# Optimization experiments

Hardware: AMD Instinct MI355X
Metric: run time of the kernel (lower is better)

The kernel has to match this reference:

```python
import math
import jax, jax.numpy as jnp
from jax import lax


D_MODEL = 1024
BATCH = 4
SEQ = 4096
DEPTH = 2

GRID_W = 64
CTX_LEN = 256
N_DIFF_HEADS = 6
DIFF_HEAD_DIM = 64
DIFF_V_DIM = 2 * DIFF_HEAD_DIM
N_FOURIER_GROUPS = 4
FOURIER_GROUP_DIM = 64
ATTN_QK_W = N_DIFF_HEADS * 2 * DIFF_HEAD_DIM
ATTN_V_W = N_DIFF_HEADS * DIFF_V_DIM
FOURIER_W = N_FOURIER_GROUPS * FOURIER_GROUP_DIM
EVEN_IN_W = 2 * ATTN_QK_W + ATTN_V_W + FOURIER_W
EVEN_MIX_W = ATTN_V_W + FOURIER_W
CONV_K = 3
N_EXPERTS = 16
EC_CAPACITY_FACTOR = 2
D_EXPERT = 1024
ROPE_BASE = 10000.0
Q_BLOCK = 128
EPS = 1e-6
N_EVEN = (DEPTH + 1) // 2
N_ODD = DEPTH // 2


def rmsnorm(x, g):
    xf = x.astype(jnp.float32)
    y = xf * lax.rsqrt(jnp.mean(xf * xf, axis=-1, keepdims=True) + EPS)
    return (y * g.astype(jnp.float32)).astype(x.dtype)


def modulate(x, g, shift, scale):
    return rmsnorm(x, g) * (1 + scale) + shift


def ada_params(cond, w_ada, b_ada):
    m = jax.nn.silu(cond) @ w_ada + b_ada
    return jnp.split(m[..., None, :], 6, axis=-1)


def axial_rope(n, dtype):
    rows = n // GRID_W
    r = jnp.repeat(jnp.arange(rows, dtype=jnp.float32), GRID_W)
    col = jnp.tile(jnp.arange(GRID_W, dtype=jnp.float32), rows)
    n_freq = DIFF_HEAD_DIM // 4
    inv = ROPE_BASE ** (-jnp.arange(n_freq, dtype=jnp.float32) / n_freq)
    ar = r[:, None] * inv
    ac = col[:, None] * inv
    ang = jnp.concatenate([ar, ar, ac, ac], axis=-1)
    return jnp.cos(ang).astype(dtype), jnp.sin(ang).astype(dtype)


def apply_rope(x, cos, sin):
    x1, x2, x3, x4 = jnp.split(x, 4, axis=-1)
    rot = jnp.concatenate([-x2, x1, -x4, x3], axis=-1)
    return x * cos[None, :, None, None, :] + rot * sin[None, :, None, None, :]


def qk_heads(t):
    return t.reshape(t.shape[0], t.shape[1], N_DIFF_HEADS, 2, DIFF_HEAD_DIM)


def v_heads(t):
    return t.reshape(t.shape[0], t.shape[1], N_DIFF_HEADS, DIFF_V_DIM)


def diff_attend(q, k, v, lam):
    s = jnp.einsum('bqhmd,bkhmd->bhmqk', q, k).astype(jnp.float32)
    p = jax.nn.softmax(s, axis=-1)
    a = p[:, :, 0] - lam * p[:, :, 1]
    return jnp.einsum('bhqk,bkhe->bqhe', a.astype(v.dtype), v)


def blocked_diff_attend(q, k, v, lam):
    b, n = q.shape[0], q.shape[1]
    qb = q.reshape(b, n // Q_BLOCK, Q_BLOCK, N_DIFF_HEADS, 2, DIFF_HEAD_DIM).swapaxes(0, 1)
    out = lax.map(lambda qq: diff_attend(qq, k, v, lam), qb)
    return out.swapaxes(0, 1).reshape(b, n, N_DIFF_HEADS, DIFF_V_DIM)


def fourier_mix(f):
    b, n = f.shape[0], f.shape[1]
    fg = f.reshape(b, n, N_FOURIER_GROUPS, FOURIER_GROUP_DIM).astype(jnp.float32)
    y = jnp.fft.fft2(fg, axes=(1, 3), norm='ortho').real
    return y.reshape(b, n, FOURIER_W).astype(f.dtype)


def merge_even(att, f, subln, lam_init, w_out):
    b, n = att.shape[0], att.shape[1]
    att = rmsnorm(att, subln) * (1.0 - lam_init)
    o = jnp.concatenate([att.reshape(b, n, ATTN_V_W), fourier_mix(f)], axis=-1)
    return o @ w_out


def even_mixer(h, hc, w_in, q_norm, k_norm, lam, subln, w_out, lam_init, cos, sin, ctx_out):
    scale = DIFF_HEAD_DIM ** -0.5
    cuts = [ATTN_QK_W, 2 * ATTN_QK_W, 2 * ATTN_QK_W + ATTN_V_W]
    q, k, v, f = jnp.split(h @ w_in, cuts, axis=-1)
    q = apply_rope(rmsnorm(qk_heads(q), q_norm), cos, sin) * scale
    k = apply_rope(rmsnorm(qk_heads(k), k_norm), cos, sin)
    qc = None
    fc = None
    if ctx_out:
        qc, kc, vc, fc = jnp.split(hc @ w_in, cuts, axis=-1)
    else:
        kc, vc = jnp.split(hc @ w_in[:, ATTN_QK_W:2 * ATTN_QK_W + ATTN_V_W], [ATTN_QK_W], axis=-1)
    kc = rmsnorm(qk_heads(kc), k_norm)
    vc = v_heads(vc)
    keys = jnp.concatenate([k, kc], axis=1)
    vals = jnp.concatenate([v_heads(v), vc], axis=1)
    y = merge_even(blocked_diff_attend(q, keys, vals, lam), f, subln, lam_init, w_out)
    yc = None
    if ctx_out:
        qc = rmsnorm(qk_heads(qc), q_norm) * scale
        yc = merge_even(diff_attend(qc, kc, vc, lam), fc, subln, lam_init, w_out)
    return y, yc


def shortconv(z, w):
    zp = jnp.pad(z, ((0, 0), (1, 1), (0, 0)))
    return w[0] * zp[:, :-2] + w[1] * zp[:, 1:-1] + w[2] * zp[:, 2:]


def odd_mixer(h, w_in, conv_w, w_out):
    bg, cg, u = jnp.split(h @ w_in, 3, axis=-1)
    return (bg * shortconv(cg * u, conv_w)) @ w_out


def ec_moe(h, w_router, w_gate, w_up, w_down):
    b, n, d = h.shape
    cap = EC_CAPACITY_FACTOR * n // N_EXPERTS
    aff = jax.nn.softmax(h.astype(jnp.float32) @ w_router.astype(jnp.float32), axis=-1)
    g, idx = lax.top_k(aff.swapaxes(1, 2), cap)
    xs = jax.vmap(lambda hb, ib: hb[ib])(h, idx)
    a = jax.nn.silu(jnp.einsum('becd,edf->becf', xs, w_gate)) * jnp.einsum('becd,edf->becf', xs, w_up)
    y = jnp.einsum('becf,efd->becd', a, w_down) * g[..., None].astype(h.dtype)
    return jax.vmap(lambda yb, ib: jnp.zeros((n, d), yb.dtype).at[ib.reshape(-1)].add(yb.reshape(-1, d)))(y, idx)


def setup_inputs(seed: int = 0) -> dict:
    key = jax.random.key(seed)
    ks = jax.random.split(key, 24)

    def nrm(k, shape, s):
        return jax.random.normal(k, shape, jnp.float32) * s

    D = D_MODEL
    return {
        'x': nrm(ks[0], (BATCH, SEQ, D), 1.0),
        'c': nrm(ks[1], (BATCH, D), 1.0),
        'ctx': nrm(ks[2], (BATCH, CTX_LEN, D), 1.0),
        'c_ctx': nrm(ks[3], (D,), 1.0),
        'ada_w': nrm(ks[4], (DEPTH, D, 6 * D), 0.5 * D ** -0.5),
        'ada_b': nrm(ks[5], (DEPTH, 6 * D), 0.02),
        'norm_mix': 1.0 + nrm(ks[6], (DEPTH, D), 0.02),
        'norm_ffn': 1.0 + nrm(ks[7], (DEPTH, D), 0.02),
        'attn_w_in': nrm(ks[8], (N_EVEN, D, EVEN_IN_W), D ** -0.5),
        'attn_q_norm': 1.0 + nrm(ks[9], (N_EVEN, DIFF_HEAD_DIM), 0.02),
        'attn_k_norm': 1.0 + nrm(ks[10], (N_EVEN, DIFF_HEAD_DIM), 0.02),
        'lam_q1': nrm(ks[11], (N_EVEN, DIFF_HEAD_DIM), 0.1),
        'lam_k1': nrm(ks[12], (N_EVEN, DIFF_HEAD_DIM), 0.1),
        'lam_q2': nrm(ks[13], (N_EVEN, DIFF_HEAD_DIM), 0.1),
        'lam_k2': nrm(ks[14], (N_EVEN, DIFF_HEAD_DIM), 0.1),
        'attn_subln': 1.0 + nrm(ks[15], (N_EVEN, DIFF_V_DIM), 0.02),
        'attn_w_out': nrm(ks[16], (N_EVEN, EVEN_MIX_W, D), EVEN_MIX_W ** -0.5),
        'conv_w_in': nrm(ks[17], (N_ODD, D, 3 * D), D ** -0.5),
        'conv_w': nrm(ks[18], (N_ODD, CONV_K, D), CONV_K ** -0.5),
        'conv_w_out': nrm(ks[19], (N_ODD, D, D), D ** -0.5),
        'router_w': nrm(ks[20], (DEPTH, D, N_EXPERTS), D ** -0.5),
        'moe_w_gate': nrm(ks[21], (DEPTH, N_EXPERTS, D, D_EXPERT), D ** -0.5),
        'moe_w_up': nrm(ks[22], (DEPTH, N_EXPERTS, D, D_EXPERT), D ** -0.5),
        'moe_w_down': nrm(ks[23], (DEPTH, N_EXPERTS, D_EXPERT, D), D_EXPERT ** -0.5),
    }


def reference(x, c, ctx, c_ctx, ada_w, ada_b, norm_mix, norm_ffn,
              attn_w_in, attn_q_norm, attn_k_norm, lam_q1, lam_k1, lam_q2, lam_k2,
              attn_subln, attn_w_out, conv_w_in, conv_w, conv_w_out,
              router_w, moe_w_gate, moe_w_up, moe_w_down):
    cos, sin = axial_rope(x.shape[1], x.dtype)
    xc = ctx
    for l in range(DEPTH):
        ctx_out = any(j % 2 == 0 for j in range(l + 1, DEPTH))
        ctx_in = (l % 2 == 0) or ctx_out
        sh_m, sc_m, g_m, sh_f, sc_f, g_f = ada_params(c, ada_w[l], ada_b[l])
        h = modulate(x, norm_mix[l], sh_m, sc_m)
        hc = None
        cg_m = cg_f = csh_f = csc_f = None
        if ctx_in:
            csh_m, csc_m, cg_m, csh_f, csc_f, cg_f = ada_params(c_ctx, ada_w[l], ada_b[l])
            hc = modulate(xc, norm_mix[l], csh_m, csc_m)
        if l % 2 == 0:
            e = l // 2
            lam_init = 0.8 - 0.6 * math.exp(-0.3 * l)
            lam = (jnp.exp(jnp.sum(lam_q1[e].astype(jnp.float32) * lam_k1[e].astype(jnp.float32)))
                   - jnp.exp(jnp.sum(lam_q2[e].astype(jnp.float32) * lam_k2[e].astype(jnp.float32)))
                   + lam_init)
            y, yc = even_mixer(h, hc, attn_w_in[e], attn_q_norm[e], attn_k_norm[e], lam,
                               attn_subln[e], attn_w_out[e], lam_init, cos, sin, ctx_out)
        else:
            o = l // 2
            y = odd_mixer(h, conv_w_in[o], conv_w[o], conv_w_out[o])
            yc = odd_mixer(hc, conv_w_in[o], conv_w[o], conv_w_out[o]) if ctx_out else None
        x = x + g_m * y
        x = x + g_f * ec_moe(modulate(x, norm_ffn[l], sh_f, sc_f),
                             router_w[l], moe_w_gate[l], moe_w_up[l], moe_w_down[l])
        if ctx_out:
            xc = xc + cg_m * yc
            xc = xc + cg_f * ec_moe(modulate(xc, norm_ffn[l], csh_f, csc_f),
                                    router_w[l], moe_w_gate[l], moe_w_up[l], moe_w_down[l])
    return x
```

## Files before the change

kernel.hip:

```cpp
#include <hip/hip_runtime.h>
#include <hip/hip_cooperative_groups.h>
#include <cstdio>
#include <cstdint>
namespace cg = cooperative_groups;

#ifndef SINGLE_LAUNCH
#define SINGLE_LAUNCH 1
#endif

typedef unsigned short bf16_t;
typedef short bf16x8 __attribute__((ext_vector_type(8)));
typedef float f32x4 __attribute__((ext_vector_type(4)));
typedef unsigned u32x4 __attribute__((ext_vector_type(4)));
typedef unsigned u32x2 __attribute__((ext_vector_type(2)));

#define NTHREADS 512
#define EPSV 1e-6f
#define NPHASES 18
#ifndef DBG_OUTK
#define DBG_OUTK 1024
#endif
#ifndef DBG_REP7
#define DBG_REP7 1
#endif
// ... 210 lines not shown
  }
}

__device__ void p0_fold(const Params& P, char* lds, int u) {
  const int tid = otid();
  float* tab = (float*)lds;
  float* wl = (float*)(lds + 256);
  const int k0 = u * 8;
  if (tid < 64) tab[tid] = cospif((float)tid * (1.f / 32.f));
  {
    const int r = tid >> 6, c4 = (tid & 63) * 4;
    *(f32x4*)(wl + r * 256 + c4) = *(const f32x4*)(P.attn_w_in + (size_t)(k0 + r) * 2560 + 2304 + c4);
  }
  __syncthreads();
  const int col = tid & 255, kh = tid >> 8, g = col >> 6, cp = col & 63;
  float sa[4] = {0.f, 0.f, 0.f, 0.f}, sb[4] = {0.f, 0.f, 0.f, 0.f};
#pragma unroll 4
  for (int c = 0; c < 64; ++c) {
    const int ph = (c * cp) & 63;
    const float tc = tab[ph], ts = tab[(ph + 48) & 63];
#pragma unroll
    for (int j = 0; j < 4; ++j) { const float w = wl[(kh * 4 + j) * 256 + g * 64 + c]; sa[j] += w * tc; sb[j] += w * ts; }
  }
  u32x2 wa, wb;
  wa.x = pk_bf16(sa[0], sa[1]); wa.y = pk_bf16(sa[2], sa[3]); wb.x = pk_bf16(sb[0], sb[1]); wb.y = pk_bf16(sb[2], sb[3]);
  *(u32x2*)(P.wt_in0 + (size_t)(2304 + col) * 1024 + k0 + kh * 4) = wa;
  *(u32x2*)(P.wt_in0 + (size_t)(2560 + col) * 1024 + k0 + kh * 4) = wb;
}

__device__ void p0_rope(const Params& P) {
  for (int i = threadIdx.x; i < 1024; i += NTHREADS) {
    const int pos = i >> 4, j = i & 15;
    const float inv = powf(10000.f, -(float)j / 16.f);
    const float ang = (float)pos * inv;
    P.rope[i] = cosf(ang);
    P.rope[1024 + i] = sinf(ang);
  }
}

#define CVT_SMALL 464
#define CVT_GU_PER 128
#define CVT_D_PER 64
#define CVT_MOE_PER_LAYER (16 * (CVT_GU_PER + CVT_D_PER))
__device__ __forceinline__ void cvt_decode(const Params& P, int t, int tid, const float*& sp, int& ld, bf16_t*& dp) {
  const float *p0, *p1;
  bf16_t* dst;
  int type;
  if (t < 144) { p0 = P.attn_w_in; p1 = p0; dst = P.wt_in0; ld = 2560; type = 0; }
  else if (t < 208) { t -= 144; p0 = P.attn_w_out; p1 = p0; dst = P.wt_out0; ld = 1024; type = 0; }
  else if (t < 336) { t -= 208; p0 = P.conv_w_in + 1024; p1 = P.conv_w_in + 2048; dst = P.wt_cin; ld = 3072; type = 1; }
  else if (t < 400) { t -= 336; p0 = P.conv_w_in; p1 = p0; dst = P.wt_cin + (size_t)2048 * 1024; ld = 3072; type = 0; }
  else if (t < 464) { t -= 400; p0 = P.conv_w_out; p1 = p0; dst = P.wt_cout; ld = 1024; type = 0; }
  else {
    t -= 464;
    const int layer = t / CVT_MOE_PER_LAYER; t -= layer * CVT_MOE_PER_LAYER;
    if (t < 16 * CVT_GU_PER) { const int mat = layer * 16 + t / CVT_GU_PER; t %= CVT_GU_PER; p0 = P.moe_gate + (size_t)mat * 1048576; p1 = P.moe_up + (size_t)mat * 1048576;
      dst = P.wt_gu + (size_t)mat * 2048 * 1024; ld = 1024; type = 1; }
    else { t -= 16 * CVT_GU_PER; const int mat = layer * 16 + t / CVT_D_PER; t %= CVT_D_PER; p0 = P.moe_down + (size_t)mat * 1048576; p1 = p0; dst = P.wt_d + (size_t)mat * 1048576; ld = 1024; type = 0; }
  }
  const int rb = t >> 2, kq = t & 3;
  {
    const int k = tid >> 3, ch = tid & 7;
    const int r = rb * 64 + ch * 8;
    const float* src;
    int col;
    if (type == 0) { src = p0; col = r; }
    else { const int j = r >> 8, q = (r & 255) >> 4, w = r & 15; col = j * 128 + (q >> 1) * 16 + w; src = (q & 1) ? p1 : p0; }
    sp = src + (size_t)(kq * 256 + k) * ld + col;
  }
  {
    const int n = tid >> 3, kc = tid & 7;
    dp = dst + (size_t)(rb * 64 + n) * 1024 + kq * 256 + kc * 8;
  }
}
__device__ __forceinline__ void cvt_load(const float* sp, int ld, f32x4 (&v)[4][2]) {
#pragma unroll
  for (int sb = 0; sb < 4; ++sb) { v[sb][0] = *(const f32x4*)(sp + (size_t)sb * 64 * ld); v[sb][1] = *(const f32x4*)(sp + (size_t)sb * 64 * ld + 4); }
}
__device__ __forceinline__ void cvt_finish(char* lds, int tid, bf16_t* dp, const f32x4 (&v)[4][2]) {
  float* tile = (float*)lds;
  {
    const int k = tid >> 3, ch = tid & 7;
#pragma unroll
    for (int sb = 0; sb < 4; ++sb) {
      float* tp = tile + sb * 4160 + k * 65 + ch * 8;
      tp[0] = v[sb][0][0]; tp[1] = v[sb][0][1]; tp[2] = v[sb][0][2]; tp[3] = v[sb][0][3]; tp[4] = v[sb][1][0]; tp[5] = v[sb][1][1]; tp[6] = v[sb][1][2]; tp[7] = v[sb][1][3];
    }
  }
  __syncthreads();
  {
    const int n = tid >> 3, kc = tid & 7;
#pragma unroll
    for (int sb = 0; sb < 4; ++sb) {
      const float* tp = tile + sb * 4160 + (kc * 8) * 65 + n;
      u32x4 w;
      w.x = pk_bf16(tp[0], tp[65]); w.y = pk_bf16(tp[130], tp[195]); w.z = pk_bf16(tp[260], tp[325]); w.w = pk_bf16(tp[390], tp[455]);
      *(u32x4*)(dp + sb * 64) = w;
    }
  }
}
__device__ __forceinline__ void cvt_stream(const Params& P, char* lds, int tfirst, int tstride, int tend) {
  const int tid = otid();
  if (tfirst >= tend) return;
  const float* sp; int ld; bf16_t* dp;
  f32x4 va[4][2], vb[4][2];
  cvt_decode(P, tfirst, tid, sp, ld, dp);
  cvt_load(sp, ld, va);
  for (int t = tfirst; t < tend; t += tstride) {
    const int tn = t + tstride;
    const bool more = tn < tend;
    bf16_t* dpn = dp;
    if (more) { const float* spn; int ldn; cvt_decode(P, tn, tid, spn, ldn, dpn); cvt_load(spn, ldn, vb); }
    __syncthreads();
    cvt_finish(lds, tid, dp, va);
    if (more) {
#pragma unroll
      for (int sb = 0; sb < 4; ++sb) { va[sb][0] = vb[sb][0]; va[sb][1] = vb[sb][1]; }
      dp = dpn;
    }
  }
}

__device__ __forceinline__ void cvt_one(const Params& P, char* lds, int t) {
  const int tid = otid();
  const float* sp; int ld; bf16_t* dp;
  f32x4 v[4][2];
  cvt_decode(P, t, tid, sp, ld, dp);
  cvt_load(sp, ld, v);
  cvt_finish(lds, tid, dp, v);
}

__device__ __forceinline__ void moe_combine_rows2(const Params& P, int l, int row0, int lane, f32x4 (&v)[2][4]) {
  const int b = row0 >> 12;
  int myslot[2];
#pragma unroll
  for (int rr = 0; rr < 2; ++rr) myslot[rr] = P.inv[(size_t)(row0 + rr) * 16 + (lane & 15)];
  f32x4 a[2][4];
  unsigned mask[2];
#pragma unroll
  for (int rr = 0; rr < 2; ++rr) {
#pragma unroll
    for (int j = 0; j < 4; ++j) a[rr][j] = (f32x4){0.f, 0.f, 0.f, 0.f};
    mask[rr] = (unsigned)(__ballot(myslot[rr] >= 0) & 0xffffull);
  }
  while (mask[0] | mask[1]) {
    int ee[2][2], sl[2][2]; float vl[2][2];
#pragma unroll
    for (int rr = 0; rr < 2; ++rr)
#pragma unroll
      for (int k = 0; k < 2; ++k) {
        if (mask[rr]) { ee[rr][k] = __builtin_ctz(mask[rr]); mask[rr] &= mask[rr] - 1u; sl[rr][k] = __builtin_amdgcn_readlane(myslot[rr], ee[rr][k]); vl[rr][k] = 1.f; }
        else { ee[rr][k] = 0; sl[rr][k] = 0; vl[rr][k] = 0.f; }
      }
    float gt[2][2]; u32x2 w[2][2][4];
#pragma unroll
    for (int rr = 0; rr < 2; ++rr)
#pragma unroll
      for (int k = 0; k < 2; ++k) {
        const int be = b * 16 + ee[rr][k];
        gt[rr][k] = P.gate[be * 512 + sl[rr][k]] * vl[rr][k];
        const bf16_t* yp = P.Y + ((size_t)be * 512 + sl[rr][k]) * 1024 + lane * 4;
#pragma unroll
        for (int j = 0; j < 4; ++j) w[rr][k][j] = *(const u32x2*)(yp + j * 256);
      }
#pragma unroll
    for (int rr = 0; rr < 2; ++rr)
#pragma unroll
      for (int k = 0; k < 2; ++k)
#pragma unroll
        for (int j = 0; j < 4; ++j) {
          a[rr][j][0] += gt[rr][k] * __uint_as_float(w[rr][k][j].x << 16); a[rr][j][1] += gt[rr][k] * __uint_as_float(w[rr][k][j].x & 0xffff0000u);
          a[rr][j][2] += gt[rr][k] * __uint_as_float(w[rr][k][j].y << 16); a[rr][j][3] += gt[rr][k] * __uint_as_float(w[rr][k][j].y & 0xffff0000u);
        }
  }
  const float* gf = P.mods + ((size_t)l * 5 + b) * 6144 + 5120;
#pragma unroll
  for (int j = 0; j < 4; ++j) {
    const f32x4 g = *(const f32x4*)(gf + j * 256 + lane * 4);
    v[0][j] += g * a[0][j]; v[1][j] += g * a[1][j];
  }
}

__device__ void phase_combine(const Params& P, int l) {
  const int tid_ = otid(); const int lane = tid_ & 63, wave = tid_ >> 6;
  for (int row0 = (blockIdx.x * 8 + wave) * 2; row0 < 16384; row0 += gridDim.x * 16) {
    const bf16_t* src = P.XB + (size_t)row0 * 1024;
    float* dstf = P.out + (size_t)row0 * 1024;
    f32x4 v[2][4];
#pragma unroll
    for (int rr = 0; rr < 2; ++rr)
#pragma unroll
      for (int j = 0; j < 4; ++j) v[rr][j] = load4_bf16(src + rr * 1024 + j * 256 + lane * 4);
    moe_combine_rows2(P, l, row0, lane, v);
#pragma unroll
    for (int rr = 0; rr < 2; ++rr)
#pragma unroll
      for (int j = 0; j < 4; ++j) *(f32x4*)(dstf + rr * 1024 + j * 256 + lane * 4) = v[rr][j];
  }
}

__device__ void phase_modulate(const Params& P, const float* xin, int l, bool with_ctx, int comb_l) {
  const int tid_ = otid(); const int lane = tid_ & 63, wave = tid_ >> 6;
  const int nrows = with_ctx ? 17408 : 16384;
  for (int row0 = (blockIdx.x * 8 + wave) * 2; row0 < nrows; row0 += gridDim.x * 16) {
    const float* src; bf16_t* dst; int mr;
    if (row0 < 16384) { src = xin + (size_t)row0 * 1024; dst = P.H + (size_t)row0 * 1024; mr = row0 >> 12; }
    else { src = P.ctx + (size_t)(row0 - 16384) * 1024; dst = P.HC + (size_t)(row0 - 16384) * 1024; mr = 4; }
    f32x4 v[2][4];
    if (comb_l >= 0) {
#pragma unroll
      for (int rr = 0; rr < 2; ++rr)
#pragma unroll
        for (int j = 0; j < 4; ++j) v[rr][j] = load4_bf16(P.XB + (size_t)(row0 + rr) * 1024 + j * 256 + lane * 4);
      moe_combine_rows2(P, comb_l, row0, lane, v);
#pragma unroll
      for (int rr = 0; rr < 2; ++rr)
#pragma unroll
        for (int j = 0; j < 4; ++j) {
          store4_bf16(P.XB + (size_t)(row0 + rr) * 1024 + j * 256 + lane * 4, v[rr][j]);
        }
    } else {
#pragma unroll
      for (int rr = 0; rr < 2; ++rr)
#pragma unroll
        for (int j = 0; j < 4; ++j) v[rr][j] = *(const f32x4*)(src + rr * 1024 + j * 256 + lane * 4);
    }
    float rinv[2];
#pragma unroll
    for (int rr = 0; rr < 2; ++rr) {
      float ss = 0.f;
#pragma unroll
      for (int j = 0; j < 4; ++j) ss += v[rr][j][0] * v[rr][j][0] + v[rr][j][1] * v[rr][j][1] + v[rr][j][2] * v[rr][j][2] + v[rr][j][3] * v[rr][j][3];
      ss = wave_sum(ss);
      rinv[rr] = rsqrtf(ss * (1.f / 1024.f) + EPSV);
    }
    const float* md = P.mods + ((size_t)l * 5 + mr) * 6144;
#pragma unroll
    for (int j = 0; j < 4; ++j) {
      const int col = j * 256 + lane * 4;
      const f32x4 g = *(const f32x4*)(P.norm_mix + l * 1024 + col), sh = *(const f32x4*)(md + col), sc = *(const f32x4*)(md + 1024 + col);
#pragma unroll
      for (int rr = 0; rr < 2; ++rr) {
        f32x4 y;
#pragma unroll
        for (int i = 0; i < 4; ++i) y[i] = (v[rr][j][i] * rinv[rr] * g[i]) * (1.f + sc[i]) + sh[i];
        store4_bf16(dst + rr * 1024 + col, y);
      }
    }
  }
}

__device__ void phase_router(const Params& P, char* lds, int l) {
  const int tid = otid(); const int lane = tid & 63, wave = tid >> 6;
  float* wl = (float*)lds;
  __syncthreads();
  for (int i = tid; i < 4096; i += NTHREADS) {
    const int d = i >> 2, q = i & 3;
    const f32x4 w = *(const f32x4*)(P.router_w + ((size_t)l * 1024 + d) * 16 + q * 4);
    wl[(q * 4 + 0) * 1024 + d] = w[0]; wl[(q * 4 + 1) * 1024 + d] = w[1]; wl[(q * 4 + 2) * 1024 + d] = w[2]; wl[(q * 4 + 3) * 1024 + d] = w[3];
  }
  __syncthreads();
  for (int row0 = (blockIdx.x * 8 + wave) * 2; row0 < 16384; row0 += gridDim.x * 16) {
    const int b = row0 >> 12;
    f32x4 v[2][4];
    float rinv[2];
#pragma unroll
    for (int rr = 0; rr < 2; ++rr) {
      const bf16_t* src = P.XB + (size_t)(row0 + rr) * 1024;
#pragma unroll
      for (int j = 0; j < 4; ++j) v[rr][j] = load4_bf16(src + j * 256 + lane * 4);
    }
#pragma unroll
    for (int rr = 0; rr < 2; ++rr) {
      float ss = 0.f;
#pragma unroll
      for (int j = 0; j < 4; ++j) ss += v[rr][j][0] * v[rr][j][0] + v[rr][j][1] * v[rr][j][1] + v[rr][j][2] * v[rr][j][2] + v[rr][j][3] * v[rr][j][3];
      ss = wave_sum(ss);
      rinv[rr] = rsqrtf(ss * (1.f / 1024.f) + EPSV);
    }
    const float* md = P.mods + ((size_t)l * 5 + b) * 6144;
#pragma unroll
    for (int j = 0; j < 4; ++j) {
      const int col = j * 256 + lane * 4;
      const f32x4 g = *(const f32x4*)(P.norm_ffn + l * 1024 + col), sh = *(const f32x4*)(md + 3072 + col), sc = *(const f32x4*)(md + 4096 + col);
#pragma unroll
      for (int rr = 0; rr < 2; ++rr) {
#pragma unroll
        for (int i = 0; i < 4; ++i) v[rr][j][i] = (v[rr][j][i] * rinv[rr] * g[i]) * (1.f + sc[i]) + sh[i];
        store4_bf16(P.H + (size_t)(row0 + rr) * 1024 + col, v[rr][j]);
      }
    }
    float v32[32];
#pragma unroll
    for (int e = 0; e < 16; ++e) {
      float a0 = 0.f, a1 = 0.f;
#pragma unroll
      for (int j = 0; j < 4; ++j) {
        const f32x4 w = *(const f32x4*)(wl + e * 1024 + j * 256 + lane * 4);
        a0 += v[0][j][0] * w[0] + v[0][j][1] * w[1] + v[0][j][2] * w[2] + v[0][j][3] * w[3];
        a1 += v[1][j][0] * w[0] + v[1][j][1] * w[1] + v[1][j][2] * w[2] + v[1][j][3] * w[3];
      }
      v32[e] = a0; v32[16 + e] = a1;
      if (e & 1) __builtin_amdgcn_sched_barrier(0);
    }
    const bool b5 = (lane & 32) != 0, b4 = (lane & 16) != 0, b3 = (lane & 8) != 0, b2 = (lane & 4) != 0, b1 = (lane & 2) != 0;
    float w16[16];
#pragma unroll
    for (int i = 0; i < 16; ++i) { const float keep = b5 ? v32[i + 16] : v32[i], send = b5 ? v32[i] : v32[i + 16]; w16[i] = keep + __shfl_xor(send, 32); }
    float w8[8];
#pragma unroll
    for (int i = 0; i < 8; ++i) { const float keep = b4 ? w16[i + 8] : w16[i], send = b4 ? w16[i] : w16[i + 8]; w8[i] = keep + __shfl_xor(send, 16); }
    float w4[4];
#pragma unroll
    for (int i = 0; i < 4; ++i) { const float keep = b3 ? w8[i + 4] : w8[i], send = b3 ? w8[i] : w8[i + 4]; w4[i] = keep + __shfl_xor(send, 8); }
    float w2[2];
#pragma unroll
    for (int i = 0; i < 2; ++i) { const float keep = b2 ? w4[i + 2] : w4[i], send = b2 ? w4[i] : w4[i + 2]; w2[i] = keep + __shfl_xor(send, 4); }
    float z = (b1 ? w2[1] : w2[0]) + __shfl_xor(b1 ? w2[0] : w2[1], 2);
    z += __shfl_xor(z, 1);
    float mx = z;
    mx = fmaxf(mx, __shfl_xor(mx, 2)); mx = fmaxf(mx, __shfl_xor(mx, 4)); mx = fmaxf(mx, __shfl_xor(mx, 8)); mx = fmaxf(mx, __shfl_xor(mx, 16));
    const float ex = __expf(z - mx);
    float sum = ex;
    sum += __shfl_xor(sum, 2); sum += __shfl_xor(sum, 4); sum += __shfl_xor(sum, 8); sum += __shfl_xor(sum, 16);
    if ((lane & 1) == 0) {
      const int rr = lane >> 5, e = (lane >> 1) & 15, n = (row0 + rr) & 4095;
      P.aff[((size_t)b * 16 + e) * 4096 + n] = ex / sum;
    }
  }
}

__device__ void topk_unit(const Params& P, char* lds, int be) {
  const int tid = otid(), lane = tid & 63, wave = tid >> 6;
  unsigned* keys = (unsigned*)lds;
  unsigned* wsum = (unsigned*)(lds + 16384);
  const float* a = P.aff + (size_t)be * 4096;
  unsigned kv[8];
#pragma unroll
  for (int i = 0; i < 8; ++i) { kv[i] = __float_as_uint(a[tid * 8 + i]); keys[tid * 8 + i] = kv[i]; }
  unsigned prefix = 0;
  for (int bit = 31; bit >= 0; --bit) {
    const unsigned cand = prefix | (1u << bit);
    unsigned cnt = 0;
#pragma unroll
    for (int i = 0; i < 8; ++i) cnt += (kv[i] >= cand) ? 1u : 0u;
#pragma unroll
    for (int o = 32; o > 0; o >>= 1) cnt += __shfl_xor(cnt, o);
    __syncthreads();
    if (lane == 0) wsum[wave] = cnt;
    __syncthreads();
    unsigned tot = 0;
#pragma unroll
    for (int w = 0; w < 8; ++w) tot += wsum[w];
    if (tot >= 512u) prefix = cand;
  }
  unsigned gt = 0, eq = 0;
#pragma unroll
  for (int i = 0; i < 8; ++i) { gt += (kv[i] > prefix) ? 1u : 0u; eq += (kv[i] == prefix) ? 1u : 0u; }
  unsigned packed = gt | (eq << 16);
  unsigned incl = packed;
#pragma unroll
  for (int o = 1; o < 64; o <<= 1) { const unsigned t = __shfl_up(incl, o); if (lane >= o) incl += t; }
  __syncthreads();
  if (lane == 63) wsum[wave] = incl;
  __syncthreads();
  unsigned base = 0, total = 0;
#pragma unroll
  for (int w = 0; w < 8; ++w) { const unsigned s = wsum[w]; if (w < wave) base += s; total += s; }
  const unsigned excl = base + incl - packed;
  unsigned gpos = excl & 0xffffu, epos = excl >> 16;
  const unsigned ngt = total & 0xffffu;
  const unsigned need = 512u - ngt;
#pragma unroll
  for (int i = 0; i < 8; ++i) {
    const int n = tid * 8 + i;
    int slot = -1;
    if (kv[i] > prefix) { slot = (int)gpos; ++gpos; }
    else if (kv[i] == prefix) { if (epos < need) slot = (int)(ngt + epos); ++epos; }
    if (slot >= 0) { P.idx[be * 512 + slot] = n; P.gate[be * 512 + slot] = __uint_as_float(kv[i]); }
    P.inv[((size_t)(be >> 4) * 4096 + n) * 16 + (be & 15)] = slot;
  }
}

__device__ void phase_conv(const Params& P) {
  const size_t nitems = (size_t)16384 * 128;
  for (size_t it = (size_t)blockIdx.x * NTHREADS + threadIdx.x; it < nitems; it += (size_t)gridDim.x * NTHREADS) {
    const int t = (int)(it >> 7), c0 = (int)(it & 127) * 8, n = t & 4095;
    const u32x4 zc = *(const u32x4*)(P.Zc + (size_t)t * 1024 + c0);
    u32x4 zp = (u32x4){0, 0, 0, 0}, zn = (u32x4){0, 0, 0, 0};
    if (n > 0) zp = *(const u32x4*)(P.Zc + (size_t)(t - 1) * 1024 + c0);
    if (n < 4095) zn = *(const u32x4*)(P.Zc + (size_t)(t + 1) * 1024 + c0);
    const u32x4 bg = *(const u32x4*)(P.BG + (size_t)t * 1024 + c0);
    u32x4 o;
#pragma unroll
    for (int i = 0; i < 4; ++i) {
      const int c = c0 + 2 * i;
      const float w00 = P.conv_w[c], w01 = P.conv_w[1024 + c], w02 = P.conv_w[2048 + c];
      const float w10 = P.conv_w[c + 1], w11 = P.conv_w[1024 + c + 1], w12 = P.conv_w[2048 + c + 1];
      const float lo = bf2f((unsigned short)(bg[i] & 0xffff)) * (w00 * bf2f((unsigned short)(zp[i] & 0xffff)) + w01 * bf2f((unsigned short)(zc[i] & 0xffff)) + w02 * bf2f((unsigned short)(zn[i] & 0xffff)));
      const float hi = bf2f((unsigned short)(bg[i] >> 16)) * (w10 * bf2f((unsigned short)(zp[i] >> 16)) + w11 * bf2f((unsigned short)(zc[i] >> 16)) + w12 * bf2f((unsigned short)(zn[i] >> 16)));
      o[i] = pk_bf16(lo, hi);
    }
    *(u32x4*)(P.OCAT + (size_t)t * 1024 + c0) = o;
  }
}

#define GEMM_PRE() const int tid = otid(), lane = tid & 63, wave = tid >> 6, wm = wave >> 2, wn = wave & 3, l15 = lane & 15, quad = lane >> 4, lr = tid >> 3, lc = ((tid & 7) ^ ((tid >> 4) & 7)) * 8;     \
  f32x4 acc[4][4]; (void)lane; (void)wm; (void)wn; (void)l15; (void)quad;

__device__ void inproj_unit(const Params& P, char* lds, int u) {
  GEMM_PRE();
  if (u < 768) {
    const int mt = u / 6, nt = u % 6;
    gemm_mainloop(lds, P.H + (size_t)(mt * 128 + lr) * 1024 + lc, P.H + (size_t)(mt * 128 + 64 + lr) * 1024 + lc, P.wt_in0 + (size_t)(nt * 256 + lr) * 1024 + lc, 1024, 1024, acc);
    const int nb = nt * 256 + wn * 64;
    const bool isq = nb < 768;
    const float* gn = isq ? P.q_norm : P.k_norm;
    f32x4 gv[4];
#pragma unroll
    for (int n = 0; n < 4; ++n) gv[n] = *(const f32x4*)(gn + n * 16 + quad * 4);
#pragma unroll
    for (int m = 0; m < 4; ++m) {
      const int t = mt * 128 + wm * 64 + m * 16 + l15, b = t >> 12, np = t & 4095, pr = np >> 6, pc = np & 63;
      float ss = 0.f;
#pragma unroll
      for (int n = 0; n < 4; ++n) ss += acc[m][n][0] * acc[m][n][0] + acc[m][n][1] * acc[m][n][1] + acc[m][n][2] * acc[m][n][2] + acc[m][n][3] * acc[m][n][3];
      ss += __shfl_xor(ss, 16); ss += __shfl_xor(ss, 32);
      const float rinv = rsqrtf(ss * (1.f / 64.f) + EPSV);
      const f32x4 cr = *(const f32x4*)(P.rope + pr * 16 + quad * 4), sr = *(const f32x4*)(P.rope + 1024 + pr * 16 + quad * 4);
      const f32x4 cc = *(const f32x4*)(P.rope + pc * 16 + quad * 4), sc = *(const f32x4*)(P.rope + 1024 + pc * 16 + quad * 4);
      f32x4 x0 = acc[m][0] * rinv * gv[0], x1 = acc[m][1] * rinv * gv[1], x2 = acc[m][2] * rinv * gv[2], x3 = acc[m][3] * rinv * gv[3];
      f32x4 y0 = x0 * cr - x1 * sr, y1 = x1 * cr + x0 * sr, y2 = x2 * cc - x3 * sc, y3 = x3 * cc + x2 * sc;
      bf16_t* dp;
      if (isq) { const float qs = 0.125f * 1.44269504f; y0 *= qs; y1 *= qs; y2 *= qs; y3 *= qs; dp = P.Q + (size_t)t * 768 + nb + quad * 4; }
      else dp = P.Kb + ((size_t)b * 4352 + np) * 768 + (nb - 768) + quad * 4;
      store4_bf16(dp, y0); store4_bf16(dp + 16, y1); store4_bf16(dp + 32, y2); store4_bf16(dp + 48, y3);
    }
  } else if (u < 1152) {
    const int id = u - 768, mt = id >> 6, nt = id & 63;
    gemm_mainloop(lds, P.wt_in0 + (size_t)(1536 + mt * 128 + lr) * 1024 + lc, P.wt_in0 + (size_t)(1536 + mt * 128 + 64 + lr) * 1024 + lc, P.H + (size_t)(nt * 256 + lr) * 1024 + lc, 1024, 1024, acc);
#pragma unroll
    for (int m = 0; m < 4; ++m) {
      const int c = mt * 128 + wm * 64 + m * 16 + l15;
#pragma unroll
      for (int n = 0; n < 4; ++n) {
        const int t = nt * 256 + wn * 64 + n * 16 + quad * 4, b = t >> 12, np = t & 4095;
        store4_bf16(P.Vt + ((size_t)b * 768 + c) * 4352 + (np & ~31) + quad * 8 + (n & 1) * 4, acc[m][n]);
      }
    }
  } else if (u < 1408) {
    const int id = u - 1152, mt = id >> 6, nt = id & 63;
    gemm_mainloop(lds, P.wt_in0 + (size_t)(2304 + mt * 128 + lr) * 1024 + lc, P.wt_in0 + (size_t)(2304 + mt * 128 + 64 + lr) * 1024 + lc, P.H + (size_t)(nt * 256 + lr) * 1024 + lc, 1024, 1024, acc);
#pragma unroll
    for (int m = 0; m < 4; ++m) {
      const int jj = mt * 128 + wm * 64 + m * 16 + l15, which = jj >> 8, cp = jj & 255;
#pragma unroll
      for (int n = 0; n < 4; ++n) {
        const int t = nt * 256 + wn * 64 + n * 16 + quad * 4, b = t >> 12, np = t & 4095;
        store4_bf16(P.Zt + ((size_t)b * 256 + cp) * 8192 + which * 4096 + np, acc[m][n]);
      }
    }
  } else if (u < 1432) {
    const int id = u - 1408, mt = id / 3, nt = id % 3;
    gemm_mainloop(lds, P.HC + (size_t)(mt * 128 + lr) * 1024 + lc, P.HC + (size_t)(mt * 128 + 64 + lr) * 1024 + lc, P.wt_in0 + (size_t)(768 + nt * 256 + lr) * 1024 + lc, 1024, 1024, acc);
    const int nb = nt * 256 + wn * 64;
    f32x4 gv[4];
#pragma unroll
    for (int n = 0; n < 4; ++n) gv[n] = *(const f32x4*)(P.k_norm + n * 16 + quad * 4);
#pragma unroll
    for (int m = 0; m < 4; ++m) {
      const int rr = mt * 128 + wm * 64 + m * 16 + l15, b = rr >> 8, j = rr & 255;
      float ss = 0.f;
#pragma unroll
      for (int n = 0; n < 4; ++n) ss += acc[m][n][0] * acc[m][n][0] + acc[m][n][1] * acc[m][n][1] + acc[m][n][2] * acc[m][n][2] + acc[m][n][3] * acc[m][n][3];
      ss += __shfl_xor(ss, 16); ss += __shfl_xor(ss, 32);
      const float rinv = rsqrtf(ss * (1.f / 64.f) + EPSV);
      bf16_t* dp = P.Kb + ((size_t)b * 4352 + 4096 + j) * 768 + nb + quad * 4;
#pragma unroll
      for (int n = 0; n < 4; ++n) store4_bf16(dp + n * 16, acc[m][n] * rinv * gv[n]);
    }
  } else {
    const int id = u - 1432, mt = id >> 2, nt = id & 3;
    gemm_mainloop(lds, P.wt_in0 + (size_t)(1536 + mt * 128 + lr) * 1024 + lc, P.wt_in0 + (size_t)(1536 + mt * 128 + 64 + lr) * 1024 + lc, P.HC + (size_t)(nt * 256 + lr) * 1024 + lc, 1024, 1024, acc);
#pragma unroll
    for (int m = 0; m < 4; ++m) {
      const int c = mt * 128 + wm * 64 + m * 16 + l15;
#pragma unroll
      for (int n = 0; n < 4; ++n) {
        const int rr = nt * 256 + wn * 64 + n * 16 + quad * 4, b = rr >> 8, j = rr & 255;
        store4_bf16(P.Vt + ((size_t)b * 768 + c) * 4352 + 4096 + (j & ~31) + quad * 8 + (n & 1) * 4, acc[m][n]);
      }
    }
  }
}

__device__ void dft_unit(const Params& P, char* lds, int id) {
  GEMM_PRE();
  const int b = id >> 4, mt = id & 15;
  const bf16_t* Bt = P.Zt + (size_t)b * 256 * 8192;
  gemm_mainloop(lds, P.dft + (size_t)(mt * 128 + lr) * 8192 + lc, P.dft + (size_t)(mt * 128 + 64 + lr) * 8192 + lc, Bt + (size_t)lr * 8192 + lc, 8192, 4096, acc);
  float* park = (float*)P.A2 + (size_t)id * 32768 + (size_t)tid * 4;
#pragma unroll
  for (int m = 0; m < 4; ++m)
#pragma unroll
    for (int n = 0; n < 4; ++n) *(f32x4*)(park + (m * 4 + n) * 2048) = acc[m][n];
  gemm_mainloop(lds, P.dft + (size_t)(mt * 128 + lr) * 8192 + 4096 + lc, P.dft + (size_t)(mt * 128 + 64 + lr) * 8192 + 4096 + lc, Bt + (size_t)lr * 8192 + 4096 + lc, 8192, 4096, acc);
#pragma unroll
  for (int m = 0; m < 4; ++m) {
    const int k = mt * 128 + wm * 64 + m * 16 + l15;
#pragma unroll
    for (int n = 0; n < 4; ++n) {
      const int col = 768 + wn * 64 + n * 16 + quad * 4;
      const f32x4 uu = *(const f32x4*)(park + (m * 4 + n) * 2048);
      store4_bf16(P.OCAT + ((size_t)b * 4096 + k) * 1024 + col, (uu + acc[m][n]) * (1.f / 512.f));
      if (k > 0) store4_bf16(P.OCAT + ((size_t)b * 4096 + (4096 - k)) * 1024 + col, (uu - acc[m][n]) * (1.f / 512.f));
    }
  }
}
__device__ void dft_nyquist_unit(const Params& P, int b) {
  const int tid = otid();
  const int cp = tid >> 1, half = tid & 1;
  const bf16_t* src = P.Zt + ((size_t)b * 256 + cp) * 8192 + half * 2048;
  float se = 0.f, so = 0.f;
#pragma unroll 8
  for (int i = 0; i < 256; ++i) {
    const u32x4 w = *(const u32x4*)(src + i * 8);
#pragma unroll
    for (int j = 0; j < 4; ++j) { se += __uint_as_float(w[j] << 16); so += __uint_as_float(w[j] & 0xffff0000u); }
  }
  float v = se - so;
  v += __shfl_xor(v, 1);
  if (half == 0) P.OCAT[((size_t)b * 4096 + 2048) * 1024 + 768 + cp] = (bf16_t)(pk_bf16(v * (1.f / 512.f), 0.f) & 0xffffu);
}

__device__ void outproj_unit(const Params& P, char* lds, int u, const bf16_t* Wt, const float* xin, int l) {
  GEMM_PRE();
  const int mt = u >> 2, nt = u & 3;
  gemm_mainloop(lds, P.OCAT + (size_t)(mt * 128 + lr) * 1024 + lc, P.OCAT + (size_t)(mt * 128 + 64 + lr) * 1024 + lc, Wt + (size_t)(nt * 256 + lr) * 1024 + lc, 1024, 1024, acc);
#pragma unroll
  for (int m = 0; m < 4; ++m) {
    const int t = mt * 128 + wm * 64 + m * 16 + l15, b = t >> 12;
#pragma unroll
    for (int n = 0; n < 4; ++n) {
      const int c = nt * 256 + wn * 64 + n * 16 + quad * 4;
      const f32x4 g = *(const f32x4*)(P.mods + ((size_t)l * 5 + b) * 6144 + 2048 + c);
      const f32x4 xv = xin ? *(const f32x4*)(xin + (size_t)t * 1024 + c) : load4_bf16(P.XB + (size_t)t * 1024 + c);
      store4_bf16(P.XB + (size_t)t * 1024 + c, xv + g * acc[m][n]);
    }
  }
}

__device__ __forceinline__ float silu_f(float v) { return v / (1.f + __expf(-v)); }

__device__ void moe_gu_unit(const Params& P, char* lds, int u, int l) {
  GEMM_PRE();
  const int mt = u & 3, b = (u >> 2) & 3, nt = (u >> 4) & 7, e = u >> 7, be = b * 16 + e;
  const int tok = P.idx[be * 512 + mt * 128 + lr], tok1 = P.idx[be * 512 + mt * 128 + 64 + lr];
  const bf16_t* Wt = P.wt_gu + ((size_t)(l * 16 + e) * 2048 + nt * 256) * 1024;
  gemm_mainloop(lds, P.H + ((size_t)b * 4096 + tok) * 1024 + lc, P.H + ((size_t)b * 4096 + tok1) * 1024 + lc, Wt + (size_t)lr * 1024 + lc, 1024, 1024, acc);
#pragma unroll
  for (int m = 0; m < 4; ++m) {
    const int rl = mt * 128 + wm * 64 + m * 16 + l15;
    bf16_t* dp = P.A2 + ((size_t)be * 512 + rl) * 1024 + nt * 128 + wn * 32 + quad * 4;
#pragma unroll
    for (int pp = 0; pp < 2; ++pp) {
      f32x4 a;
#pragma unroll
      for (int r = 0; r < 4; ++r) a[r] = silu_f(acc[m][2 * pp][r]) * acc[m][2 * pp + 1][r];
      store4_bf16(dp + pp * 16, a);
    }
  }
}

__device__ void moe_down_unit(const Params& P, char* lds, int u, int l) {
  GEMM_PRE();
  const int mt = u & 3, b = (u >> 2) & 3, nt = (u >> 4) & 3, e = u >> 6, be = b * 16 + e;
  const bf16_t* Wt = P.wt_d + ((size_t)(l * 16 + e) * 1024 + nt * 256) * 1024;
  gemm_mainloop(lds, P.A2 + ((size_t)be * 512 + mt * 128 + lr) * 1024 + lc, P.A2 + ((size_t)be * 512 + mt * 128 + 64 + lr) * 1024 + lc, Wt + (size_t)lr * 1024 + lc, 1024, 1024, acc);
#pragma unroll
  for (int m = 0; m < 4; ++m) {
    const int rl = mt * 128 + wm * 64 + m * 16 + l15;
    bf16_t* yp = P.Y + ((size_t)be * 512 + rl) * 1024 + nt * 256 + wn * 64 + quad * 4;
#pragma unroll
    for (int n = 0; n < 4; ++n) store4_bf16(yp + n * 16, acc[m][n]);
  }
}

__device__ void convin_unit(const Params& P, char* lds, int u) {
  GEMM_PRE();
  const int mt = u / 12, nt = u % 12;
  const bf16_t* Wt = P.wt_cin + (size_t)nt * 256 * 1024;
  gemm_mainloop(lds, P.H + (size_t)(mt * 128 + lr) * 1024 + lc, P.H + (size_t)(mt * 128 + 64 + lr) * 1024 + lc, Wt + (size_t)lr * 1024 + lc, 1024, 1024, acc);
#pragma unroll
  for (int m = 0; m < 4; ++m) {
    const int t = mt * 128 + wm * 64 + m * 16 + l15;
    if (nt < 8) {
      bf16_t* dp = P.Zc + (size_t)t * 1024 + nt * 128 + wn * 32 + quad * 4;
      store4_bf16(dp, acc[m][0] * acc[m][1]);
      store4_bf16(dp + 16, acc[m][2] * acc[m][3]);
    } else {
      bf16_t* dp = P.BG + (size_t)t * 1024 + (nt - 8) * 256 + wn * 64 + quad * 4;
#pragma unroll
      for (int n = 0; n < 4; ++n) store4_bf16(dp + n * 16, acc[m][n]);
    }
  }
}

__device__ void attn_unit(const Params& P, char* lds, int u) {
  const int tid = otid(), lane = tid & 63, wave = tid >> 6, l15 = lane & 15, quad = lane >> 4;
  const int qg = wave & 3, sm = wave >> 2;
  const int qblk = u & 31, h = (u >> 5) % 6, b = u / 192;
  const int q0 = qblk * 128 + qg * 32;
  float lam;
  {
    const float a = wave_sum(P.lam_q1[lane] * P.lam_k1[lane]), c = wave_sum(P.lam_q2[lane] * P.lam_k2[lane]);
    lam = __expf(a) - __expf(c) + 0.2f;
  }
  float negM;
  {
    float gq = fabsf(P.q_norm[lane]), gk = fabsf(P.k_norm[lane]);
#pragma unroll
    for (int o_ = 32; o_ > 0; o_ >>= 1) { gq = fmaxf(gq, __shfl_xor(gq, o_)); gk = fmaxf(gk, __shfl_xor(gk, o_)); }
    negM = -(gq * gk * (8.f * 1.44269504f) * 1.02f + 0.5f);
  }
  bf16x8 qf[2][2];
#pragma unroll
  for (int qb = 0; qb < 2; ++qb)
#pragma unroll
    for (int ds = 0; ds < 2; ++ds)
      qf[qb][ds] = *(const bf16x8*)(P.Q + (size_t)(b * 4096 + q0 + qb * 16 + l15) * 768 + h * 128 + sm * 64 + ds * 32 + quad * 8);
  f32x4 o[8][2];
#pragma unroll
  for (int eb = 0; eb < 8; ++eb) { o[eb][0] = (f32x4){0.f, 0.f, 0.f, 0.f}; o[eb][1] = (f32x4){0.f, 0.f, 0.f, 0.f}; }
  f32x4 lsum[2] = {(f32x4){0.f, 0.f, 0.f, 0.f}, (f32x4){0.f, 0.f, 0.f, 0.f}};
  const bf16x8 ones8 = {(short)0x3F80, (short)0x3F80, (short)0x3F80, (short)0x3F80, (short)0x3F80, (short)0x3F80, (short)0x3F80, (short)0x3F80};
  const int kkey = tid >> 3, gch = (tid & 7) ^ ((tid >> 4) & 7);
  const bf16_t* kp0 = P.Kb + ((size_t)b * 4352 + kkey) * 768 + h * 128 + gch * 8;
  const bf16_t* vp0 = P.Vt + ((size_t)b * 768 + h * 128 + kkey) * 4352 + gch * 8;
  const bf16_t* vp1 = vp0 + (size_t)64 * 4352;
  char* lw = lds + __builtin_amdgcn_readfirstlane(wave) * 1024;
  glds16(kp0, lw); glds16(kp0 + 64, lw + 8192); glds16(vp0, lw + 16384); glds16(vp1, lw + 24576);
  __syncthreads();
  const int NT = 68;
  int koff[2], voff[2][2];
#pragma unroll
  for (int ds = 0; ds < 2; ++ds) koff[ds] = l15 * 128 + (((ds * 4 + quad) ^ ((l15 >> 1) & 7)) * 16);
#pragma unroll
  for (int ks = 0; ks < 2; ++ks) {
    const int c0 = ks * 4 + (quad >> 1), c1 = c0 + 2, wi = (quad & 1) * 8;
    voff[ks][0] = l15 * 128 + ((c0 ^ (l15 & 7)) * 16) + wi;
    voff[ks][1] = l15 * 128 + ((c1 ^ (l15 & 7)) * 16) + wi;
  }
  for (int kt = 0; kt < NT; ++kt) {
    const int cur = kt & 1;
    const bool more = kt + 1 < NT;
    if (more) {
      const size_t ko = (size_t)(kt + 1) * 64 * 768;
      char* nb = lw + (cur ^ 1) * 32768;
      glds16(kp0 + ko, nb); glds16(kp0 + ko + 64, nb + 8192); glds16(vp0 + (kt + 1) * 64, nb + 16384); glds16(vp1 + (kt + 1) * 64, nb + 24576);
    }
    const char* Ks = lds + cur * 32768 + sm * 8192;
    const char* Vs = lds + cur * 32768 + 16384;
    f32x4 s[4][2];
#pragma unroll
    for (int kb = 0; kb < 4; ++kb) { s[kb][0] = (f32x4){negM, negM, negM, negM}; s[kb][1] = (f32x4){negM, negM, negM, negM}; }
#pragma unroll
    for (int kb = 0; kb < 4; ++kb)
#pragma unroll
      for (int ds = 0; ds < 2; ++ds) {
        const bf16x8 kf = *(const bf16x8*)(Ks + koff[ds] + kb * 2048);
        s[kb][0] = mfma16(kf, qf[0][ds], s[kb][0]);
        s[kb][1] = mfma16(kf, qf[1][ds], s[kb][1]);
      }
    bf16x8 pf[2][2];
    __builtin_amdgcn_sched_barrier(0);
#pragma unroll
    for (int qb = 0; qb < 2; ++qb) {
#pragma unroll
      for (int kb = 0; kb < 4; ++kb)
#pragma unroll
        for (int r = 0; r < 4; ++r) s[kb][qb][r] = __builtin_amdgcn_exp2f(s[kb][qb][r]);
#pragma unroll
      for (int ks = 0; ks < 2; ++ks) {
        u32x4 w;
        w.x = pk_bf16(s[2 * ks][qb][0], s[2 * ks][qb][1]); w.y = pk_bf16(s[2 * ks][qb][2], s[2 * ks][qb][3]);
        w.z = pk_bf16(s[2 * ks + 1][qb][0], s[2 * ks + 1][qb][1]); w.w = pk_bf16(s[2 * ks + 1][qb][2], s[2 * ks + 1][qb][3]);
        pf[qb][ks] = __builtin_bit_cast(bf16x8, w);
      }
    }
    __builtin_amdgcn_sched_barrier(0);
#pragma unroll
    for (int ks = 0; ks < 2; ++ks) { lsum[0] = mfma16(ones8, pf[0][ks], lsum[0]); lsum[1] = mfma16(ones8, pf[1][ks], lsum[1]); }
#pragma unroll
    for (int eb = 0; eb < 8; ++eb)
#pragma unroll
      for (int ks = 0; ks < 2; ++ks) {
        const bf16x8 vf = *(const bf16x8*)(Vs + koff[ks] + eb * 2048);
        o[eb][0] = mfma16(vf, pf[0][ks], o[eb][0]);
        o[eb][1] = mfma16(vf, pf[1][ks], o[eb][1]);
        if (ks == 1 && (eb & 1)) __builtin_amdgcn_sched_barrier(0);
      }
    __builtin_amdgcn_sched_barrier(0);
    __syncthreads();
  }
#pragma unroll
  for (int qb = 0; qb < 2; ++qb) {
    const float inv = 1.f / lsum[qb][0];
#pragma unroll
    for (int eb = 0; eb < 8; ++eb) o[eb][qb] *= inv;
  }
  float* comb = (float*)lds;
  if (sm == 1) {
#pragma unroll
    for (int eb = 0; eb < 8; ++eb)
#pragma unroll
      for (int qb = 0; qb < 2; ++qb)
#pragma unroll
        for (int r = 0; r < 4; ++r) comb[(qg * 64 + eb * 8 + qb * 4 + r) * 64 + lane] = o[eb][qb][r];
  }
  __syncthreads();
  if (sm == 0) {
#pragma unroll
    for (int qb = 0; qb < 2; ++qb) {
      float ss = 0.f;
#pragma unroll
      for (int eb = 0; eb < 8; ++eb)
#pragma unroll
        for (int r = 0; r < 4; ++r) { const float v = o[eb][qb][r] - lam * comb[(qg * 64 + eb * 8 + qb * 4 + r) * 64 + lane]; o[eb][qb][r] = v; ss += v * v; }
      ss += __shfl_xor(ss, 16); ss += __shfl_xor(ss, 32);
      const float rinv = rsqrtf(ss * (1.f / 128.f) + EPSV) * 0.8f;
      bf16_t* dp = P.OCAT + (size_t)(b * 4096 + q0 + qb * 16 + l15) * 1024 + h * 128 + quad * 4;
#pragma unroll
      for (int eb = 0; eb < 8; ++eb) {
        const f32x4 g = *(const f32x4*)(P.subln + eb * 16 + quad * 4);
        store4_bf16(dp + eb * 16, o[eb][qb] * rinv * g);
      }
    }
// ... 207 lines not shown
```

Before: 1.637 ms.

## Store MoE expert outputs as FP8 and block the conv phase over rows

The MoE down-projection now writes its per-expert outputs Y as packed FP8 instead of bf16, and the combine step reads and decodes them with FP8 convert instructions. This halves the bytes of the expert-output intermediate on both the write and the gather. The conv phase now has each thread handle 8 consecutive tokens, so neighbouring Zc rows and the conv weights are loaded once and reused. FP8 storage of expert outputs lowers precision and may exceed the accuracy tolerance.

```diff
diff --git a/kernel.hip b/kernel.hip
--- a/kernel.hip
+++ b/kernel.hip
@@ -386,16 +386,16 @@
         if (mask[rr]) { ee[rr][k] = __builtin_ctz(mask[rr]); mask[rr] &= mask[rr] - 1u; sl[rr][k] = __builtin_amdgcn_readlane(myslot[rr], ee[rr][k]); vl[rr][k] = 1.f; }
         else { ee[rr][k] = 0; sl[rr][k] = 0; vl[rr][k] = 0.f; }
       }
-    float gt[2][2]; u32x2 w[2][2][4];
+    float gt[2][2]; unsigned w[2][2][4];
 #pragma unroll
     for (int rr = 0; rr < 2; ++rr)
 #pragma unroll
       for (int k = 0; k < 2; ++k) {
         const int be = b * 16 + ee[rr][k];
         gt[rr][k] = P.gate[be * 512 + sl[rr][k]] * vl[rr][k];
-        const bf16_t* yp = P.Y + ((size_t)be * 512 + sl[rr][k]) * 1024 + lane * 4;
-#pragma unroll
-        for (int j = 0; j < 4; ++j) w[rr][k][j] = *(const u32x2*)(yp + j * 256);
+        const unsigned char* yp = (const unsigned char*)P.Y + ((size_t)be * 512 + sl[rr][k]) * 1024 + lane * 4;
+#pragma unroll
+        for (int j = 0; j < 4; ++j) w[rr][k][j] = *(const unsigned*)(yp + j * 256);
       }
 #pragma unroll
     for (int rr = 0; rr < 2; ++rr)
@@ -403,8 +403,9 @@
       for (int k = 0; k < 2; ++k)
 #pragma unroll
         for (int j = 0; j < 4; ++j) {
-          a[rr][j][0] += gt[rr][k] * __uint_as_float(w[rr][k][j].x << 16); a[rr][j][1] += gt[rr][k] * __uint_as_float(w[rr][k][j].x & 0xffff0000u);
-          a[rr][j][2] += gt[rr][k] * __uint_as_float(w[rr][k][j].y << 16); a[rr][j][3] += gt[rr][k] * __uint_as_float(w[rr][k][j].y & 0xffff0000u);
+          const int wv_ = (int)w[rr][k][j];
+          a[rr][j][0] += gt[rr][k] * __builtin_amdgcn_cvt_f32_fp8(wv_, 0); a[rr][j][1] += gt[rr][k] * __builtin_amdgcn_cvt_f32_fp8(wv_, 1);
+          a[rr][j][2] += gt[rr][k] * __builtin_amdgcn_cvt_f32_fp8(wv_, 2); a[rr][j][3] += gt[rr][k] * __builtin_amdgcn_cvt_f32_fp8(wv_, 3);
         }
   }
   const float* gf = P.mods + ((size_t)l * 5 + b) * 6144 + 5120;
@@ -617,25 +618,33 @@
 }
 
 __device__ void phase_conv(const Params& P) {
-  const size_t nitems = (size_t)16384 * 128;
+  const size_t nitems = (size_t)2048 * 128;
   for (size_t it = (size_t)blockIdx.x * NTHREADS + threadIdx.x; it < nitems; it += (size_t)gridDim.x * NTHREADS) {
-    const int t = (int)(it >> 7), c0 = (int)(it & 127) * 8, n = t & 4095;
-    const u32x4 zc = *(const u32x4*)(P.Zc + (size_t)t * 1024 + c0);
-    u32x4 zp = (u32x4){0, 0, 0, 0}, zn = (u32x4){0, 0, 0, 0};
-    if (n > 0) zp = *(const u32x4*)(P.Zc + (size_t)(t - 1) * 1024 + c0);
-    if (n < 4095) zn = *(const u32x4*)(P.Zc + (size_t)(t + 1) * 1024 + c0);
-    const u32x4 bg = *(const u32x4*)(P.BG + (size_t)t * 1024 + c0);
-    u32x4 o;
-#pragma unroll
-    for (int i = 0; i < 4; ++i) {
-      const int c = c0 + 2 * i;
-      const float w00 = P.conv_w[c], w01 = P.conv_w[1024 + c], w02 = P.conv_w[2048 + c];
-      const float w10 = P.conv_w[c + 1], w11 = P.conv_w[1024 + c + 1], w12 = P.conv_w[2048 + c + 1];
-      const float lo = bf2f((unsigned short)(bg[i] & 0xffff)) * (w00 * bf2f((unsigned short)(zp[i] & 0xffff)) + w01 * bf2f((unsigned short)(zc[i] & 0xffff)) + w02 * bf2f((unsigned short)(zn[i] & 0xffff)));
-      const float hi = bf2f((unsigned short)(bg[i] >> 16)) * (w10 * bf2f((unsigned short)(zp[i] >> 16)) + w11 * bf2f((unsigned short)(zc[i] >> 16)) + w12 * bf2f((unsigned short)(zn[i] >> 16)));
-      o[i] = pk_bf16(lo, hi);
-    }
-    *(u32x4*)(P.OCAT + (size_t)t * 1024 + c0) = o;
+    const int tb = (int)(it >> 7), c0 = (int)(it & 127) * 8, t0 = tb * 8, n0 = t0 & 4095;
+    u32x4 z[10], bg[8];
+    z[0] = (u32x4){0, 0, 0, 0}; z[9] = (u32x4){0, 0, 0, 0};
+    if (n0 > 0) z[0] = *(const u32x4*)(P.Zc + (size_t)(t0 - 1) * 1024 + c0);
+#pragma unroll
+    for (int r = 0; r < 8; ++r) { z[r + 1] = *(const u32x4*)(P.Zc + (size_t)(t0 + r) * 1024 + c0); bg[r] = *(const u32x4*)(P.BG + (size_t)(t0 + r) * 1024 + c0); }
+    if (n0 + 8 < 4096) z[9] = *(const u32x4*)(P.Zc + (size_t)(t0 + 8) * 1024 + c0);
+    float w0[8], w1[8], w2[8];
+#pragma unroll
+    for (int q = 0; q < 2; ++q) {
+      const f32x4 a = *(const f32x4*)(P.conv_w + c0 + q * 4), b = *(const f32x4*)(P.conv_w + 1024 + c0 + q * 4), c = *(const f32x4*)(P.conv_w + 2048 + c0 + q * 4);
+#pragma unroll
+      for (int i = 0; i < 4; ++i) { w0[q * 4 + i] = a[i]; w1[q * 4 + i] = b[i]; w2[q * 4 + i] = c[i]; }
+    }
+#pragma unroll
+    for (int r = 0; r < 8; ++r) {
+      u32x4 o;
+#pragma unroll
+      for (int i = 0; i < 4; ++i) {
+        const float lo = bf2f((unsigned short)(bg[r][i] & 0xffff)) * (w0[2 * i] * bf2f((unsigned short)(z[r][i] & 0xffff)) + w1[2 * i] * bf2f((unsigned short)(z[r + 1][i] & 0xffff)) + w2[2 * i] * bf2f((unsigned short)(z[r + 2][i] & 0xffff)));
+        const float hi = bf2f((unsigned short)(bg[r][i] >> 16)) * (w0[2 * i + 1] * bf2f((unsigned short)(z[r][i] >> 16)) + w1[2 * i + 1] * bf2f((unsigned short)(z[r + 1][i] >> 16)) + w2[2 * i + 1] * bf2f((unsigned short)(z[r + 2][i] >> 16)));
+        o[i] = pk_bf16(lo, hi);
+      }
+      *(u32x4*)(P.OCAT + (size_t)(t0 + r) * 1024 + c0) = o;
+    }
   }
 }
 
@@ -814,9 +823,14 @@
 #pragma unroll
   for (int m = 0; m < 4; ++m) {
     const int rl = mt * 128 + wm * 64 + m * 16 + l15;
-    bf16_t* yp = P.Y + ((size_t)be * 512 + rl) * 1024 + nt * 256 + wn * 64 + quad * 4;
-#pragma unroll
-    for (int n = 0; n < 4; ++n) store4_bf16(yp + n * 16, acc[m][n]);
+    unsigned char* yp = (unsigned char*)P.Y + ((size_t)be * 512 + rl) * 1024 + nt * 256 + wn * 64 + quad * 4;
+#pragma unroll
+    for (int n = 0; n < 4; ++n) {
+      int pk_ = 0;
+      pk_ = __builtin_amdgcn_cvt_pk_fp8_f32(acc[m][n][0], acc[m][n][1], pk_, false);
+      pk_ = __builtin_amdgcn_cvt_pk_fp8_f32(acc[m][n][2], acc[m][n][3], pk_, true);
+      *(unsigned*)(yp + n * 16) = (unsigned)pk_;
+    }
   }
 }
 
```

Result: no change. 1.624 ms (-0.8%).
